# Optimization experiments

Measured on AMD Instinct MI355X. Metric: run time of the kernel, lower is better.

Reference implementation:

```python
import math
import jax, jax.numpy as jnp
from jax import lax

D_MODEL = 1024
BATCH = 4
SEQ = 8192
DEPTH = 2

GRID_W = 64
CTX_LEN = 256
N_BRANCH = 4
BRANCH_WIDTH = 256
POOL_WIDTH = 256
POOL_GROUPS = 4
POOL_GROUP_DIM = POOL_WIDTH // POOL_GROUPS
POOL_WINDOWS = (2, 4, 8, 16)
NA_HEADS = 4
NA_HEAD_DIM = 64
NA_WIDTH = NA_HEADS * NA_HEAD_DIM
NA_ROWS = 8
NA_COLS = 16
DIFF_HEADS = 4
DIFF_HEAD_DIM = 32
DIFF_QK_WIDTH = DIFF_HEADS * 2 * DIFF_HEAD_DIM
DIFF_V_WIDTH = DIFF_HEADS * 2 * DIFF_HEAD_DIM
MLA_HEADS = 4
MLA_NOPE_DIM = 64
MLA_ROPE_DIM = 32
MLA_V_DIM = 64
MLA_Q_RANK = 256
MLA_KV_RANK = 128
FFN_HIDDEN = 2816
N_ADA = 9
ROPE_BASE = 10000.0
Q_BLOCK = 128
NORM_EPS = 1e-6
NEG_INF = -1e30
MIX_SPLITS = (POOL_WIDTH, NA_WIDTH, NA_WIDTH, NA_WIDTH, DIFF_QK_WIDTH, DIFF_QK_WIDTH, DIFF_V_WIDTH, MLA_Q_RANK, MLA_KV_RANK, MLA_ROPE_DIM, N_BRANCH * D_MODEL)
MIX_IN_WIDTH = sum(MIX_SPLITS)


def rmsnorm(x, g):
    xf = x.astype(jnp.float32)
    y = xf * lax.rsqrt(jnp.mean(xf * xf, axis=-1, keepdims=True) + NORM_EPS)
    return (y * g.astype(jnp.float32)).astype(x.dtype)


def modulate(xn, shift, scale):
    return xn * (1 + scale) + shift


def swiglu(x, w_in, w_out):
    a, b = jnp.split(x @ w_in, 2, axis=-1)
    return (jax.nn.silu(a) * b) @ w_out


def split_heads(t, h):
    b, n, _ = t.shape
    return t.reshape(b, n, h, -1).transpose(0, 2, 1, 3)


def merge_heads(t):
    b, h, n, d = t.shape
    return t.transpose(0, 2, 1, 3).reshape(b, n, h * d)


def split_mix(proj):
    points, acc = [], 0
    for w in MIX_SPLITS[:-1]:
        acc += w
        points.append(acc)
    return jnp.split(proj, points, axis=-1)


def rope_tables(n, rot_dim):
    t = jnp.arange(n, dtype=jnp.int32)
    pos = jnp.stack([t // GRID_W, t % GRID_W], axis=0).astype(jnp.float32)
    half = rot_dim // 2
    inv = ROPE_BASE ** (-jnp.arange(0, half, 2, dtype=jnp.float32) / half)
    ang = pos[:, :, None] * inv
    return jnp.cos(ang), jnp.sin(ang)


def apply_axial_rope(x, cos, sin):
    half = x.shape[-1] // 2
    quarter = half // 2
    outs = []
    for a in range(2):
        xa = x[..., a * half:(a + 1) * half].astype(jnp.float32)
        x1, x2 = xa[..., :quarter], xa[..., quarter:]
        outs.append(x1 * cos[a] - x2 * sin[a])
        outs.append(x1 * sin[a] + x2 * cos[a])
    return jnp.concatenate(outs, axis=-1).astype(x.dtype)


def sweep_query_blocks(fn, q, axis):
    n = q.shape[axis]
    nb = n // Q_BLOCK
    qb = q.reshape(q.shape[:axis] + (nb, Q_BLOCK) + q.shape[axis + 1:])
    qb = jnp.moveaxis(qb, axis, 0)
    out = lax.map(fn, qb)
    out = jnp.moveaxis(out, 0, 2)
    return out.reshape(out.shape[:2] + (n, out.shape[-1]))


def softmax_attend(q, k, v, scale):
    s = jnp.einsum('bhqd,bhkd->bhqk', q, k).astype(jnp.float32) * scale
    p = jax.nn.softmax(s, axis=-1).astype(v.dtype)
    return jnp.einsum('bhqk,bhkd->bhqd', p, v)


def centred_mean_minus_self(u, w):
    n = u.shape[1]
    cs = jnp.cumsum(u.astype(jnp.float32), axis=1)
    cs = jnp.pad(cs, ((0, 0), (1, 0), (0, 0)))
    i = jnp.arange(n)
    lo = jnp.clip(i - w // 2, 0, n)
    hi = jnp.clip(i - w // 2 + w, 0, n)
    cnt = (hi - lo).astype(jnp.float32)
    mean = (cs[:, hi] - cs[:, lo]) / cnt[None, :, None]
    return mean.astype(u.dtype) - u


def pool_mixer(u, w_grp, scale):
    b, n, _ = u.shape
    ug = u.reshape(b, n, POOL_GROUPS, POOL_GROUP_DIM)
    pooled = jnp.stack([centred_mean_minus_self(ug[:, :, g], w) for g, w in enumerate(POOL_WINDOWS)], axis=2)
    y = jnp.einsum('bngc,gce->bnge', pooled, w_grp).reshape(b, n, POOL_WIDTH)
    return y * scale


def neighbourhood_attention(q, k, v, kc, vc, rpb):
    b, h, n, dh = q.shape
    rows = n // GRID_W
    kr = min(NA_ROWS, rows)
    scale = dh ** -0.5
    r = jnp.arange(rows)
    key_rows = jnp.clip(r - kr // 2, 0, rows - kr)[:, None] + jnp.arange(kr)[None, :]
    j = jnp.arange(GRID_W)
    col_start = jnp.clip(j - NA_COLS // 2, 0, GRID_W - NA_COLS)
    col_ok = (j[None, :] >= col_start[:, None]) & (j[None, :] < col_start[:, None] + NA_COLS)
    dr = key_rows - r[:, None]
    dc = jnp.clip(j[None, :] - j[:, None] + NA_COLS - 1, 0, 2 * NA_COLS - 2)
    bias = jnp.take(rpb[:, dr + NA_ROWS - 1], dc, axis=-1).astype(jnp.float32)
    bias = jnp.where(col_ok, bias, NEG_INF).transpose(0, 1, 3, 2, 4)
    qg = q.reshape(b, h, rows, GRID_W, dh)
    kg = k.reshape(b, h, rows, GRID_W, dh)[:, :, key_rows]
    vg = v.reshape(b, h, rows, GRID_W, dh)[:, :, key_rows]
    s_loc = jnp.einsum('bhrqd,bhrikd->bhrqik', qg, kg).astype(jnp.float32) * scale + bias[None]
    s_ctx = jnp.einsum('bhrqd,bhld->bhrql', qg, kc).astype(jnp.float32) * scale
    n_loc = kr * GRID_W
    s = jnp.concatenate([s_loc.reshape(b, h, rows, GRID_W, n_loc), s_ctx], axis=-1)
    p = jax.nn.softmax(s, axis=-1).astype(v.dtype)
    p_loc = p[..., :n_loc].reshape(b, h, rows, GRID_W, kr, GRID_W)
    out = jnp.einsum('bhrqik,bhrikd->bhrqd', p_loc, vg) + jnp.einsum('bhrql,bhld->bhrqd', p[..., n_loc:], vc)
    return out.reshape(b, h, n, dh)


def diff_heads(t):
    b, n, _ = t.shape
    return t.reshape(b, n, DIFF_HEADS, 2, DIFF_HEAD_DIM).transpose(0, 2, 3, 1, 4)


def diff_attend(q, k, v, lam):
    s = jnp.einsum('bhcqd,bhckd->bhcqk', q, k).astype(jnp.float32) * DIFF_HEAD_DIM ** -0.5
    p = jax.nn.softmax(s, axis=-1)
    w = (p[:, :, 0] - lam * p[:, :, 1]).astype(v.dtype)
    return jnp.einsum('bhqk,bhke->bhqe', w, v)


def mla_project(qa, kva, kr, lp, rope):
    q = split_heads(rmsnorm(qa, lp['mla_q_norm_g']) @ lp['mla_w_qb'], MLA_HEADS)
    kv = split_heads(rmsnorm(kva, lp['mla_kv_norm_g']) @ lp['mla_w_kvb'], MLA_HEADS)
    q_nope, q_rope = q[..., :MLA_NOPE_DIM], q[..., MLA_NOPE_DIM:]
    k_nope, v = kv[..., :MLA_NOPE_DIM], kv[..., MLA_NOPE_DIM:]
    kr = kr[:, None]
    if rope is not None:
        q_rope = apply_axial_rope(q_rope, *rope)
        kr = apply_axial_rope(kr, *rope)
    q = jnp.concatenate([q_nope, q_rope], axis=-1)
    k = jnp.concatenate([k_nope, jnp.broadcast_to(kr, k_nope.shape[:-1] + (MLA_ROPE_DIM,))], axis=-1)
    return q, k, v


def merge_branches(ys, gate, w_branch, w_out):
    b, n, _ = gate.shape
    g = jax.nn.sigmoid(gate).reshape(b, n, N_BRANCH, D_MODEL)
    merged = g[:, :, 0] * (ys[0] @ w_branch[0])
    for i in range(1, N_BRANCH):
        merged = merged + g[:, :, i] * (ys[i] @ w_branch[i])
    return merged @ w_out


def token_mixing(u, uc, lp, lam_init, rope_diff, rope_mla, ctx_out):
    (a_pool, a_nq, a_nk, a_nv, a_dq, a_dk, a_dv, a_mq, a_mkv, a_mkr, a_gate) = split_mix(u @ lp['mix_w_in'])
    (c_pool, c_nq, c_nk, c_nv, c_dq, c_dk, c_dv, c_mq, c_mkv, c_mkr, c_gate) = split_mix(uc @ lp['mix_w_in'])
    y_pool = pool_mixer(a_pool, lp['pool_w'], lp['pool_scale'])
    nk_c, nv_c = split_heads(c_nk, NA_HEADS), split_heads(c_nv, NA_HEADS)
    y_na = merge_heads(neighbourhood_attention(split_heads(a_nq, NA_HEADS), split_heads(a_nk, NA_HEADS), split_heads(a_nv, NA_HEADS), nk_c, nv_c, lp['na_rpb']))
    dl = lp['diff_lambda'].astype(jnp.float32)
    lam = jnp.exp(jnp.sum(dl[0] * dl[1])) - jnp.exp(jnp.sum(dl[2] * dl[3])) + lam_init
    dq = apply_axial_rope(diff_heads(a_dq), *rope_diff)
    dk = apply_axial_rope(diff_heads(a_dk), *rope_diff)
    dv = split_heads(a_dv, DIFF_HEADS)
    dq_c, dk_c, dv_c = diff_heads(c_dq), diff_heads(c_dk), split_heads(c_dv, DIFF_HEADS)
    dk_all = jnp.concatenate([dk, dk_c], axis=3)
    dv_all = jnp.concatenate([dv, dv_c], axis=2)
    d_out = sweep_query_blocks(lambda qb: diff_attend(qb, dk_all, dv_all, lam), dq, axis=3)
    def diff_post(o):
        return merge_heads(rmsnorm(o, lp['diff_subln_g']) * (1.0 - lam_init))
    y_diff = diff_post(d_out)
    mla_scale = (MLA_NOPE_DIM + MLA_ROPE_DIM) ** -0.5
    mq, mk, mv = mla_project(a_mq, a_mkv, a_mkr, lp, rope_mla)
    mq_c, mk_c, mv_c = mla_project(c_mq, c_mkv, c_mkr, lp, None)
    mk_all = jnp.concatenate([mk, mk_c], axis=2)
    mv_all = jnp.concatenate([mv, mv_c], axis=2)
    y_mla = merge_heads(sweep_query_blocks(lambda qb: softmax_attend(qb, mk_all, mv_all, mla_scale), mq, axis=2))
    y = merge_branches([y_pool, y_na, y_diff, y_mla], a_gate, lp['branch_w_out'], lp['mix_w_out'])
    if not ctx_out:
        return y, None
    yc_pool = pool_mixer(c_pool, lp['pool_w'], lp['pool_scale'])
    yc_na = merge_heads(softmax_attend(split_heads(c_nq, NA_HEADS), nk_c, nv_c, NA_HEAD_DIM ** -0.5))
    yc_diff = diff_post(diff_attend(dq_c, dk_c, dv_c, lam))
    yc_mla = merge_heads(softmax_attend(mq_c, mk_c, mv_c, mla_scale))
    yc = merge_branches([yc_pool, yc_na, yc_diff, yc_mla], c_gate, lp['branch_w_out'], lp['mix_w_out'])
    return y, yc


def trunk_layer(h, hc, ada_lat, ada_ctx, lp, lam_init, rope_diff, rope_mla, ctx_out):
    m = jnp.split(ada_lat[:, None, :], N_ADA, axis=-1)
    mc = jnp.split(ada_ctx[None, :], N_ADA, axis=-1)

    def ffn_update(t, mod, sub, ffn_idx):
        tn = modulate(rmsnorm(t, lp['norm_g'][sub]), mod[3 * sub], mod[3 * sub + 1])
        return t + 0.5 * mod[3 * sub + 2] * swiglu(tn, lp['ffn_w_in'][ffn_idx], lp['ffn_w_out'][ffn_idx])

    h = ffn_update(h, m, 0, 0)
    hc = ffn_update(hc, mc, 0, 0)
    u = modulate(rmsnorm(h, lp['norm_g'][1]), m[3], m[4])
    uc = modulate(rmsnorm(hc, lp['norm_g'][1]), mc[3], mc[4])
    y, yc = token_mixing(u, uc, lp, lam_init, rope_diff, rope_mla, ctx_out)
    h = h + m[5] * y
    h = ffn_update(h, m, 2, 1)
    if ctx_out:
        hc = hc + mc[5] * yc
        hc = ffn_update(hc, mc, 2, 1)
    return h, hc


def setup_inputs(seed: int = 0) -> dict:
    key = jax.random.key(seed)
# ... rest of the reference not shown
```

## Files before the change

kernel.hip:

```cpp
#include <hip/hip_runtime.h>
#include <hip/hip_cooperative_groups.h>
#include <cstdio>
namespace cg = cooperative_groups;

#define LAS __attribute__((address_space(3)))
typedef unsigned short bf16_t;
typedef short bf16x8 __attribute__((ext_vector_type(8)));
typedef short s16x4 __attribute__((ext_vector_type(4)));
typedef float f32x4 __attribute__((ext_vector_type(4)));
typedef float f32x16 __attribute__((ext_vector_type(16)));
typedef unsigned u32x4 __attribute__((ext_vector_type(4)));
typedef unsigned u32x2 __attribute__((ext_vector_type(2)));

#ifndef PROBE_MASK
#define PROBE_MASK 0
#endif
#ifndef N_LAUNCH_MODE
#define N_LAUNCH_MODE 1
#endif

constexpr int RL = 32768, RA = 33792, FH = 2816;
constexpr int PJW = 2304;
constexpr int C_NQ = 256, C_NK = 512, C_NV = 768, C_DQ = 1024, C_DK = 1280, C_DV = 1536, C_MQ = 1792, C_MKV = 2048, C_MKR = 2176;
constexpr float LOG2E = 1.4426950408889634f;
// ... 349 lines not shown
                    if (cg0 < 384) {
                        const float rs = RSTD[row * 2];
#pragma unroll
                        for (int n = 0; n < 2; ++n)
#pragma unroll
                            for (int j = 0; j < 4; ++j) v[4 * n + j] = acc[ai][bj][m][n][j] * rs;
                        const int d0 = cg0 % 96;
                        if (d0 == 64) {
                            const bool lat = row < RL; const int t = row & 8191; const int pos = (fq >> 1) ? (t & 63) : (t >> 6); const bool isx2 = fq & 1;
#pragma unroll
                            for (int e = 0; e < 8; ++e) {
                                const float pr = shflx(v[e], 16);
                                const float2 cs = RT[pos * 8 + e];
                                const float r = isx2 ? (pr * cs.y + v[e] * cs.x) : (v[e] * cs.x - pr * cs.y);
                                v[e] = lat ? r : v[e];
                            }
                        }
                        u32x4 w; w.x = cvt_pk_bf16(v[0], v[1]); w.y = cvt_pk_bf16(v[2], v[3]); w.z = cvt_pk_bf16(v[4], v[5]); w.w = cvt_pk_bf16(v[6], v[7]);
                        *(u32x4*)(MQ + (size_t)row * 384 + cg0 + 8 * fq) = w;
                    } else {
                        const float rs = RSTD[row * 2 + 1];
#pragma unroll
                        for (int n = 0; n < 2; ++n)
#pragma unroll
                            for (int j = 0; j < 4; ++j) v[4 * n + j] = acc[ai][bj][m][n][j] * rs;
                        const int cp = cg0 - 384, hd = cp >> 7, d0 = cp & 127;
                        u32x4 w; w.x = cvt_pk_bf16(v[0], v[1]); w.y = cvt_pk_bf16(v[2], v[3]); w.z = cvt_pk_bf16(v[4], v[5]); w.w = cvt_pk_bf16(v[6], v[7]);
                        if (d0 < 64) *(u32x4*)(MK + (size_t)row * 384 + hd * 96 + d0 + 8 * fq) = w;
                        else *(u32x4*)(MV + (size_t)row * 256 + hd * 64 + (d0 - 64) + 8 * fq) = w;
                    }
                }
        }
    }
};
struct EpiMerge {
    static constexpr bool PERM = true, HOOK = true;
    const unsigned char* G8; bf16_t* MG;
    __device__ __forceinline__ void hook(f32x4 (&acc)[2][2][4][2], const Unit& u, int nb, int wr, int wc, int fr, int fq) const {
        const int row0 = u.pm * 256 + wr * 64 + fr, c0 = u.pn * 256 + wc * 32 + 8 * fq;
#pragma unroll
        for (int ai = 0; ai < 2; ++ai) {
            u32x2 ga[4][2], gb[4][2];
#pragma unroll
            for (int m = 0; m < 4; ++m)
#pragma unroll
                for (int bj = 0; bj < 2; ++bj) { const int row = row0 + ai * 128 + m * 16, c = c0 + bj * 128;
                    ga[m][bj] = *(const u32x2*)(G8 + g8_off(row, (nb - 1) * 1024 + c)); gb[m][bj] = *(const u32x2*)(G8 + g8_off(row, nb * 1024 + c)); }
#pragma unroll
            for (int m = 0; m < 4; ++m)
#pragma unroll
                for (int bj = 0; bj < 2; ++bj)
#pragma unroll
                    for (int e = 0; e < 8; ++e) { const unsigned qa = ((e < 4 ? ga[m][bj].x : ga[m][bj].y) >> (8 * (e & 3))) & 255u, qb = ((e < 4 ? gb[m][bj].x : gb[m][bj].y) >> (8 * (e & 3))) & 255u;
                        acc[ai][bj][m][e >> 2][e & 3] *= ((float)qa + 0.5f) * fast_rcp((float)qb + 0.5f); }
            __builtin_amdgcn_sched_barrier(0);
        }
    }
    __device__ __forceinline__ void operator()(const f32x4 (&acc)[2][2][4][2], const Unit& u, int wr, int wc, int fr, int fq) const {
        const int row0 = u.pm * 256 + wr * 64 + fr, c0 = u.pn * 256 + wc * 32 + 8 * fq;
#pragma unroll
        for (int ai = 0; ai < 2; ++ai) {
            u32x2 gq[4][2];
#pragma unroll
            for (int m = 0; m < 4; ++m)
#pragma unroll
                for (int bj = 0; bj < 2; ++bj) gq[m][bj] = *(const u32x2*)(G8 + g8_off(row0 + ai * 128 + m * 16, 3 * 1024 + c0 + bj * 128));
#pragma unroll
            for (int m = 0; m < 4; ++m)
#pragma unroll
                for (int bj = 0; bj < 2; ++bj) {
                    const int row = row0 + ai * 128 + m * 16, c = c0 + bj * 128;
                    float v[8];
#pragma unroll
                    for (int e = 0; e < 8; ++e) { const unsigned q = ((e < 4 ? gq[m][bj].x : gq[m][bj].y) >> (8 * (e & 3))) & 255u; v[e] = ((float)q + 0.5f) * (1.0f / 256.0f) * acc[ai][bj][m][e >> 2][e & 3]; }
                    u32x4 w; w.x = cvt_pk_bf16(v[0], v[1]); w.y = cvt_pk_bf16(v[2], v[3]); w.z = cvt_pk_bf16(v[4], v[5]); w.w = cvt_pk_bf16(v[6], v[7]);
                    *(u32x4*)(MG + (size_t)row * 1024 + c) = w;
                }
            __builtin_amdgcn_sched_barrier(0);
        }
    }
};

template <class F>
__device__ __forceinline__ void wt_rows64(bf16_t* dst, int K, F srcval, int ldd = 0) {
    if (ldd == 0) ldd = K;
    const int tid_ = opaque_tid(); const int nl = tid_ & 63, kq = tid_ >> 6;
    for (int k0 = kq * 8; k0 < K; k0 += 64) {
        float v[8];
#pragma unroll
        for (int j = 0; j < 8; ++j) v[j] = srcval(nl, k0 + j);
        u32x4 w; w.x = cvt_pk_bf16(v[0], v[1]); w.y = cvt_pk_bf16(v[2], v[3]); w.z = cvt_pk_bf16(v[4], v[5]); w.w = cvt_pk_bf16(v[6], v[7]);
        *(u32x4*)(dst + (size_t)nl * ldd + k0) = w;
    }
}

__device__ void layer_prep_phase(PK p, int l, LAS unsigned char* lds) {
    unsigned char* ws = p->ws;
    const int nW = 404, nItems = nW + (l == 0 ? 288 + 1 : 0);
    for (int it = opaque_bid(); it < nItems; it += opaque_gdim()) {
        if (it < 176) {
            const int f = it / 88, j = it % 88; const float* src = p->ffn_w_in + ((size_t)(l * 2 + f) * 1024) * 5632;
            bf16_t* dst = (bf16_t*)(ws + OFF_W1) + ((size_t)f * 5632 + j * 64) * 1024;
            wt_rows64(dst, 1024, [&](int nl, int k) { const int np = j * 64 + nl, pn = np >> 8, wi = np & 255; const int col = wi < 128 ? pn * 128 + wi : FH + pn * 128 + (wi - 128); return src[(size_t)k * 5632 + col]; });
        } else if (it < 208) {
            const int q = it - 176, f = q / 16, j = q % 16; const float* src = p->ffn_w_out + ((size_t)(l * 2 + f) * FH) * 1024;
            bf16_t* dst = (bf16_t*)(ws + OFF_W2) + ((size_t)f * 1024 + j * 64) * FH;
            wt_rows64(dst, FH, [&](int nl, int k) { return src[(size_t)k * 1024 + j * 64 + nl]; });
        } else if (it < 308) {
            const int j = it - 208; const float* src = p->mix_w_in + (size_t)l * 1024 * 6304;
            bf16_t* dst = (bf16_t*)(ws + OFF_WM) + (size_t)j * 64 * 1024;
            wt_rows64(dst, 1024, [&](int nl, int k) { const int np = j * 64 + nl; const int col = np < 2208 ? np : (np < 2304 ? -1 : np - 96); return col < 0 ? 0.f : src[(size_t)k * 6304 + col]; });
        } else if (it < 324) {
            const int j = it - 308; const float* src = p->mix_w_out + (size_t)l * 1024 * 1024;
            bf16_t* dst = (bf16_t*)(ws + OFF_WO) + (size_t)j * 64 * 1024;
            wt_rows64(dst, 1024, [&](int nl, int k) { return src[(size_t)k * 1024 + j * 64 + nl]; });
        } else if (it < 372) {
            const int q = it - 324, bi = 1 + q / 16, j = q % 16; const float* src = p->branch_w_out + ((size_t)(l * 4 + bi) * 256) * 1024;
            bf16_t* dst = (bf16_t*)(ws + OFF_WB) + (size_t)j * 64 * 1024 + bi * 256;
            wt_rows64(dst, 256, [&](int nl, int k) { return src[(size_t)k * 1024 + j * 64 + nl]; }, 1024);
        } else if (it < 388) {
            const int j = it - 372; const float* wb = p->branch_w_out + ((size_t)(l * 4) * 256) * 1024; const float* pw = p->pool_w + (size_t)l * 4 * 64 * 64; const float* ps = p->pool_scale + l * 256;
            bf16_t* dst = (bf16_t*)(ws + OFF_WB) + (size_t)j * 64 * 1024;
            wt_rows64(dst, 256, [&](int nl, int k) { const int gI = k >> 6, n = j * 64 + nl; const float* pr = pw + (size_t)k * 64; float s = 0.f;
                for (int e = 0; e < 64; ++e) s += pr[e] * ps[gI * 64 + e] * wb[(size_t)(gI * 64 + e) * 1024 + n]; return s; }, 1024);
        } else if (it < 404) {
            const int j = it - 388; const float* wq = p->mla_w_qb + (size_t)l * 256 * 384; const float* wk = p->mla_w_kvb + (size_t)l * 128 * 512;
            const float* gq = p->mla_q_norm_g + l * 256; const float* gk = p->mla_kv_norm_g + l * 128;
            bf16_t* dst = (bf16_t*)(ws + OFF_WL) + (size_t)j * 64 * 384;
            wt_rows64(dst, 384, [&](int nl, int k) { const int n = j * 64 + nl;
                if (n < 384) return k < 256 ? gq[k] * wq[(size_t)k * 384 + n] : 0.f;
                if (n < 896) return k >= 256 ? gk[k - 256] * wk[(size_t)(k - 256) * 512 + (n - 384)] : 0.f;
                return 0.f; });
        } else if (it < 404 + 288) {
            const int q = it - 404, ll = q / 144, cb = q % 144;
            LAS float* sc = (LAS float*)lds;
            LAS float* red = (LAS float*)(lds + 5 * 1024 * 4);
            __syncthreads();
            for (int i = opaque_tid(); i < 5 * 1024; i += 512) { const int r = i >> 10, k = i & 1023; const float cv = r < 4 ? p->c[r * 1024 + k] : p->c_ctx[k]; sc[i] = cv * sigmoidf_(cv); }
            __syncthreads();
            const int jl = opaque_tid() & 63, kg = opaque_tid() >> 6; const int col = cb * 64 + jl;
            const float* wsrc = p->ada_w + (size_t)ll * 1024 * 9216 + col;
            float a0 = 0.f, a1 = 0.f, a2 = 0.f, a3 = 0.f, a4 = 0.f;
            for (int k = kg * 128; k < kg * 128 + 128; ++k) { const float wv = wsrc[(size_t)k * 9216]; a0 += sc[k] * wv; a1 += sc[1024 + k] * wv; a2 += sc[2048 + k] * wv; a3 += sc[3072 + k] * wv; a4 += sc[4096 + k] * wv; }
            red[(kg * 5 + 0) * 64 + jl] = a0; red[(kg * 5 + 1) * 64 + jl] = a1; red[(kg * 5 + 2) * 64 + jl] = a2; red[(kg * 5 + 3) * 64 + jl] = a3; red[(kg * 5 + 4) * 64 + jl] = a4;
            __syncthreads();
            if (opaque_tid() < 320) { const int r = opaque_tid() >> 6; float s = p->ada_b[ll * 9216 + col];
                for (int q2 = 0; q2 < 8; ++q2) s += red[(q2 * 5 + r) * 64 + jl];
                ((float*)(ws + OFF_MOD))[(size_t)(ll * 5 + r) * 9216 + col] = s; }
        } else {
            for (int i = opaque_tid(); i < 1024; i += 512) { const int pos = i >> 3, fi = i & 7; const float inv = exp2f(-(float)fi * 0.125f * 13.287712379549449f); const float ang = (float)pos * inv;
                ((float2*)(ws + OFF_ROPE))[i] = make_float2(cosf(ang), sinf(ang)); }
        }
    }
}

__device__ void norm_mod_phase(const float* srcL, const float* srcC, float* cpyL, float* cpyC, const float* g, const float* mod, bf16_t* TN, int nrows, const float* pb, int nsl) {
    const int tid_ = opaque_tid(); const int lane = tid_ & 63, gw = opaque_bid() * 8 + (tid_ >> 6), nw = opaque_gdim() * 8;
    for (int row = gw; row < nrows; row += nw) {
        const bool lat = row < RL;
        const float* sp = lat ? srcL + (size_t)row * 1024 : srcC + (size_t)(row - RL) * 1024;
        const float* mp = mod + (lat ? (row >> 13) : 4) * 9216;
        f32x4 v[4]; float ss = 0.f;
#pragma unroll
        for (int j = 0; j < 4; ++j) v[j] = *(const f32x4*)(sp + 256 * j + 4 * lane);
        if (!lat && nsl > 0) {
            for (int sl = 0; sl < nsl; ++sl) { const float* pp = pb + ((size_t)sl * 1024 + (row - RL)) * 1024;
#pragma unroll
                for (int j = 0; j < 4; ++j) v[j] += *(const f32x4*)(pp + 256 * j + 4 * lane); }
            float* wp = (float*)sp;
#pragma unroll
            for (int j = 0; j < 4; ++j) *(f32x4*)(wp + 256 * j + 4 * lane) = v[j];
        }
#pragma unroll
        for (int j = 0; j < 4; ++j) ss += v[j][0] * v[j][0] + v[j][1] * v[j][1] + v[j][2] * v[j][2] + v[j][3] * v[j][3];
        if (cpyL) { float* cp = lat ? cpyL + (size_t)row * 1024 : cpyC + (size_t)(row - RL) * 1024;
#pragma unroll
            for (int j = 0; j < 4; ++j) *(f32x4*)(cp + 256 * j + 4 * lane) = v[j]; }
        ss = wave_sum(ss);
        const float rstd = rsqrtf(ss * (1.0f / 1024.0f) + NEPS);
#pragma unroll
        for (int j = 0; j < 4; ++j) {
            const int col = 256 * j + 4 * lane;
            const f32x4 gg = *(const f32x4*)(g + col), sh = *(const f32x4*)(mp + col), sc = *(const f32x4*)(mp + 1024 + col);
            float o[4];
#pragma unroll
            for (int e = 0; e < 4; ++e) o[e] = (v[j][e] * rstd * gg[e]) * (1.0f + sc[e]) + sh[e];
            u32x2 w; w.x = cvt_pk_bf16(o[0], o[1]); w.y = cvt_pk_bf16(o[2], o[3]);
            *(u32x2*)(TN + (size_t)row * 1024 + col) = w;
        }
    }
}
__device__ void final_norm_phase(float* H, const float* g) {
    const int tid_ = opaque_tid(); const int lane = tid_ & 63, gw = opaque_bid() * 8 + (tid_ >> 6), nw = opaque_gdim() * 8;
    for (int row = gw; row < RL; row += nw) {
        float* sp = H + (size_t)row * 1024; f32x4 v[4]; float ss = 0.f;
#pragma unroll
        for (int j = 0; j < 4; ++j) { v[j] = *(const f32x4*)(sp + 256 * j + 4 * lane); ss += v[j][0] * v[j][0] + v[j][1] * v[j][1] + v[j][2] * v[j][2] + v[j][3] * v[j][3]; }
        ss = wave_sum(ss);
        const float rstd = rsqrtf(ss * (1.0f / 1024.0f) + NEPS);
#pragma unroll
        for (int j = 0; j < 4; ++j) { const f32x4 gg = *(const f32x4*)(g + 256 * j + 4 * lane); *(f32x4*)(sp + 256 * j + 4 * lane) = v[j] * rstd * gg; }
    }
}

__device__ void prep_phase(PK p) {
    unsigned char* ws = p->ws;
    bf16_t* PJ = (bf16_t*)(ws + OFF_B); bf16_t* YB = (bf16_t*)(ws + OFF_A); bf16_t* MK = (bf16_t*)(ws + OFF_MK); float* RSTD = (float*)(ws + OFF_RSTD);
    const float2* RT = (const float2*)(ws + OFF_ROPE);
    const int tid_ = opaque_tid(); const int lane = tid_ & 63, gw = opaque_bid() * 8 + (tid_ >> 6), nw = opaque_gdim() * 8;
    for (int row = gw; row < RA; row += nw) {
        const bool lat = row < RL;
        int t, n; if (lat) { t = row & 8191; n = 8192; } else { t = (row - RL) & 255; n = 256; }
        const int sbase = row - t;
        bf16_t* prow = PJ + (size_t)row * PJW;
        {
// ... 22 lines not shown
#pragma unroll
                for (int i = 0; i < 8; ++i) { const float2 cs = RT[pos * 8 + i]; const float o1 = x1[i] * cs.x - x2[i] * cs.y, o2 = x1[i] * cs.y + x2[i] * cs.x; x1[i] = o1; x2[i] = o2; } }
            u32x4 w0, w1; w0.x = cvt_pk_bf16(x1[0], x1[1]); w0.y = cvt_pk_bf16(x1[2], x1[3]); w0.z = cvt_pk_bf16(x1[4], x1[5]); w0.w = cvt_pk_bf16(x1[6], x1[7]);
            w1.x = cvt_pk_bf16(x2[0], x2[1]); w1.y = cvt_pk_bf16(x2[2], x2[3]); w1.z = cvt_pk_bf16(x2[4], x2[5]); w1.w = cvt_pk_bf16(x2[6], x2[7]);
            if (iskr) {
#pragma unroll
                for (int hh = 0; hh < 4; ++hh) { bf16_t* kp = MK + (size_t)row * 384 + hh * 96 + 64 + a * 16; *(u32x4*)kp = w0; *(u32x4*)(kp + 8) = w1; }
            } else if (lat) { *(u32x4*)ep = w0; *(u32x4*)(ep + 8) = w1; }
        }
    }
}

#define MFMA32(a, b, c) __builtin_amdgcn_mfma_f32_32x32x16_bf16((a), (b), (c), 0, 0, 0)
typedef float f32x2 __attribute__((ext_vector_type(2)));
template <int MODE>
__device__ __forceinline__ void attn_item(PK p, int l, LAS unsigned char* lds, int b, int h, int qb, bool ctxq, float lam, float lam_init) {
    constexpr int NCOMP = (MODE == 1) ? 2 : 1, NKS = (MODE == 0) ? 4 : ((MODE == 1) ? 2 : 6), KW = NCOMP * NKS * 16, KCH = KW / 8, KSTR = KW * 2 + 16, VSTR = 192;
    constexpr int KBUF = 64 * KSTR, VBUF = 64 * VSTR, BUFSZ = KBUF + VBUF, BIAS_OFF = 3 * BUFSZ;
    constexpr bool STAG = (MODE != 0);
    const int tid = opaque_tid(), w = tid >> 6, lane = tid & 63, g = lane >> 5, l32 = lane & 31;
    unsigned char* ws = p->ws;
    const bf16_t* PJ = (const bf16_t*)(ws + OFF_B);
    const bf16_t *Qp, *Kp, *Vp; int ldq, ldk, ldv, outoff; float scale;
    if (MODE == 0) { Qp = PJ + C_NQ + 64 * h; Kp = PJ + C_NK + 64 * h; Vp = PJ + C_NV + 64 * h; ldq = ldk = ldv = PJW; outoff = 256 + 64 * h; scale = 0.125f; }
    else if (MODE == 1) { Qp = PJ + C_DQ + 64 * h; Kp = PJ + C_DK + 64 * h; Vp = PJ + C_DV + 64 * h; ldq = ldk = ldv = PJW; outoff = 512 + 64 * h; scale = 0.17677669529663687f; }
    else { Qp = (const bf16_t*)(ws + OFF_D) + 96 * h; Kp = (const bf16_t*)(ws + OFF_MK) + 96 * h; Vp = (const bf16_t*)(ws + OFF_MV) + 64 * h; ldq = ldk = 384; ldv = 256; outoff = 768 + 64 * h; scale = 0.10206207261596575f; }
    const float cs = scale * LOG2E;
    int qrow0, loc0, nloc;
    if (ctxq) { qrow0 = RL + b * 256; loc0 = 0; nloc = 0; }
    else { qrow0 = b * 8192 + qb * 256;
        if (MODE == 0) { const int r0 = qb * 4; loc0 = clampi(r0 - 4, 0, 120); nloc = clampi(r0 - 1, 0, 120) + 8 - loc0; } else { loc0 = 0; nloc = 128; } }
    const int nt = nloc + 4;
    const bool nabias = (MODE == 0) && !ctxq;
    const bool late = STAG && (w >= 4);
    const int rw = qb * 4 + (w >> 1), sw = clampi(rw - 4, 0, 120);
    const int jq = 32 * (w & 1) + l32, cst = clampi(jq - 8, 0, 48);
    if (nabias && tid < 465) ((LAS float*)(lds + BIAS_OFF))[tid] = p->na_rpb[(size_t)(l * 4 + h) * 465 + tid] * LOG2E;

    const size_t qrow = (size_t)qrow0 + 32 * w + l32;
    bf16x8 qf[NCOMP * NKS];
#pragma unroll
    for (int i = 0; i < NCOMP * NKS; ++i) {
        const u32x4 raw = *(const u32x4*)(Qp + qrow * ldq + 16 * i + 8 * g);
        u32x4 sc4; sc4.x = cvt_pk_bf16(bf_lo(raw.x) * cs, bf_hi(raw.x) * cs); sc4.y = cvt_pk_bf16(bf_lo(raw.y) * cs, bf_hi(raw.y) * cs);
        sc4.z = cvt_pk_bf16(bf_lo(raw.z) * cs, bf_hi(raw.z) * cs); sc4.w = cvt_pk_bf16(bf_lo(raw.w) * cs, bf_hi(raw.w) * cs);
        qf[i] = __builtin_bit_cast(bf16x8, sc4);
    }

    const int kr0 = tid / KCH, kc0 = tid % KCH, kr1 = (tid + 512) / KCH, kc1 = (tid + 512) % KCH, vr = tid >> 3, vc = tid & 7;
    const bool hask1 = (KCH == 12) && (tid < 256);
    u32x4 rk0, rk1 = (u32x4){0u, 0u, 0u, 0u}, rv;
#define TILE_ROW(t) ((t) < nloc ? (b * 8192 + 64 * (loc0 + (t))) : (RL + b * 256 + 64 * ((t) - nloc)))
#define LOAD_TILE(t) do { const size_t _tb = (size_t)TILE_ROW(t); rk0 = *(const u32x4*)(Kp + (_tb + kr0) * ldk + kc0 * 8); \
        if (hask1) rk1 = *(const u32x4*)(Kp + (_tb + kr1) * ldk + kc1 * 8); rv = *(const u32x4*)(Vp + (_tb + vr) * ldv + vc * 8); } while (0)
#define STORE_TILE(buf) do { LAS unsigned char* _kb = lds + (buf) * BUFSZ; *(LAS u32x4*)(_kb + kr0 * KSTR + kc0 * 16) = rk0; \
        if (hask1) *(LAS u32x4*)(_kb + kr1 * KSTR + kc1 * 16) = rk1; *(LAS u32x4*)(_kb + KBUF + vr * VSTR + vc * 16) = rv; } while (0)

    float mrun[NCOMP], lsum[NCOMP]; f32x16 O[NCOMP][2];
#pragma unroll
    for (int c = 0; c < NCOMP; ++c) { mrun[c] = -1e30f; lsum[c] = 0.f;
#pragma unroll
        for (int dt = 0; dt < 2; ++dt)
#pragma unroll
            for (int r = 0; r < 16; ++r) O[c][dt][r] = 0.f; }
    bf16x8 P[NCOMP][2][2];
#pragma unroll
    for (int c = 0; c < NCOMP; ++c)
#pragma unroll
        for (int kt = 0; kt < 2; ++kt)
#pragma unroll
            for (int s2 = 0; s2 < 2; ++s2) P[c][kt][s2] = (bf16x8){0, 0, 0, 0, 0, 0, 0, 0};

    LOAD_TILE(0); STORE_TILE(0); __syncthreads();
    const int koff = l32 * KSTR + g * 16;
    const int i16 = lane & 15, tq = i16 >> 2, tp = i16 & 3, blk = (lane >> 4) & 1;
    const int voff = (4 * g + tq) * VSTR + (16 * blk + 4 * tp) * 2;
#define PV_TILE(buf) do { LAS unsigned char* _vb = lds + (buf) * BUFSZ + KBUF + voff; \
        _Pragma("unroll") for (int kt = 0; kt < 2; ++kt) { bf16x8 vf[2][2]; \
            _Pragma("unroll") for (int s2 = 0; s2 < 2; ++s2) _Pragma("unroll") for (int dt = 0; dt < 2; ++dt) { LAS unsigned char* vp = _vb + (32 * kt + 16 * s2) * VSTR + dt * 64; \
                const s16x4 lo = __builtin_amdgcn_ds_read_tr16_b64_v4i16((LAS s16x4*)vp); const s16x4 hi = __builtin_amdgcn_ds_read_tr16_b64_v4i16((LAS s16x4*)(vp + 8 * VSTR)); \
                vf[s2][dt] = __builtin_shufflevector(lo, hi, 0, 1, 2, 3, 4, 5, 6, 7); } \
            _Pragma("unroll") for (int s2 = 0; s2 < 2; ++s2) _Pragma("unroll") for (int dt = 0; dt < 2; ++dt) _Pragma("unroll") for (int c = 0; c < NCOMP; ++c) O[c][dt] = MFMA32(vf[s2][dt], P[c][kt][s2], O[c][dt]); } } while (0)

    bool pend = false; int pbuf = 0, cbuf = 0;
    for (int t = 0; t < nt; ++t) {
        const bool more = (t + 1 < nt);
        if (more) LOAD_TILE(t + 1);
        bool active = true; int krow = 0;
        if (nabias && t < nloc) { krow = loc0 + t; active = (krow >= sw) && (krow < sw + 8); }
        if (active) {
            LAS unsigned char* Kb = lds + cbuf * BUFSZ + koff;
            f32x16 S[NCOMP][2];
#pragma unroll
            for (int c = 0; c < NCOMP; ++c)
#pragma unroll
                for (int kt = 0; kt < 2; ++kt) {
                    bf16x8 kf[NKS];
#pragma unroll
                    for (int ks = 0; ks < NKS; ++ks) kf[ks] = *(const LAS bf16x8*)(Kb + kt * 32 * KSTR + (c * NKS + ks) * 32);
#pragma unroll
                    for (int r = 0; r < 16; ++r) S[c][kt][r] = 0.f;
#pragma unroll
                    for (int ks = 0; ks < NKS; ++ks) S[c][kt] = MFMA32(kf[ks], qf[c * NKS + ks], S[c][kt]);
                }
            if (STAG && late && pend) PV_TILE(pbuf);
#pragma unroll
            for (int c = 0; c < NCOMP; ++c) {
                float mx = -1e30f;
                if (nabias && t < nloc) {
                    const LAS float* bt = (const LAS float*)(lds + BIAS_OFF) + (krow - rw + 7) * 31;
#pragma unroll
                    for (int kt = 0; kt < 2; ++kt)
#pragma unroll
                        for (int r = 0; r < 16; ++r) { const int jk = 32 * kt + (r & 3) + 8 * (r >> 2) + 4 * g; const bool ok = (jk >= cst) && (jk < cst + 16);
                            const float bv = bt[clampi(jk - jq + 15, 0, 30)]; const float xv = ok ? (S[c][kt][r] + bv) : -1e30f; S[c][kt][r] = xv; mx = fmaxf(mx, xv); }
                } else {
#pragma unroll
                    for (int kt = 0; kt < 2; ++kt)
#pragma unroll
                        for (int r = 0; r < 16; r += 2) mx = fmaxf(fmaxf(mx, S[c][kt][r]), S[c][kt][r + 1]);
                }
                mx = fmaxf(mx, shflx(mx, 32));
                const float mnew = fmaxf(mrun[c], mx);
                if (__any(mnew > mrun[c])) {
                    const float alpha = fast_exp2(mrun[c] - mnew); lsum[c] *= alpha;
#pragma unroll
                    for (int dt = 0; dt < 2; ++dt) O[c][dt] *= alpha;
                    mrun[c] = mnew;
                }
                f32x2 rs2 = (f32x2){0.f, 0.f}; const f32x2 m2 = (f32x2){mnew, mnew};
#pragma unroll
                for (int kt = 0; kt < 2; ++kt)
#pragma unroll
                    for (int r = 0; r < 16; r += 2) { const f32x2 d = (f32x2){S[c][kt][r], S[c][kt][r + 1]} - m2; S[c][kt][r] = d.x; S[c][kt][r + 1] = d.y; }
#pragma unroll
                for (int kt = 0; kt < 2; ++kt)
#pragma unroll
                    for (int r = 0; r < 16; ++r) S[c][kt][r] = fast_exp2(S[c][kt][r]);
#pragma unroll
                for (int kt = 0; kt < 2; ++kt)
#pragma unroll
                    for (int s2 = 0; s2 < 2; ++s2) { u32x4 pk;
#pragma unroll
                        for (int e = 0; e < 4; ++e) { const f32x2 ev = (f32x2){S[c][kt][8 * s2 + 2 * e], S[c][kt][8 * s2 + 2 * e + 1]}; rs2 += ev; pk[e] = cvt_pk_bf16(ev.x, ev.y); }
                        P[c][kt][s2] = __builtin_bit_cast(bf16x8, pk); }
                lsum[c] += rs2.x + rs2.y;
            }
            if (!(STAG && late)) PV_TILE(cbuf); else { pend = true; pbuf = cbuf; }
        }
        const int nbuf = (cbuf == 2) ? 0 : cbuf + 1;
        if (more) STORE_TILE(nbuf);
        __syncthreads();
        cbuf = nbuf;
    }
    if (STAG && late && pend) PV_TILE(pbuf);
#undef PV_TILE
#undef TILE_ROW
#undef LOAD_TILE
#undef STORE_TILE
    float inv[NCOMP];
#pragma unroll
    for (int c = 0; c < NCOMP; ++c) { const float lt = lsum[c] + shflx(lsum[c], 32); inv[c] = 1.0f / lt; }
    bf16_t* op = (bf16_t*)(ws + OFF_A) + qrow * 1024 + outoff;
    if (MODE == 1) {
        const float li1 = lam * inv[NCOMP - 1]; float ss = 0.f;
#pragma unroll
        for (int dt = 0; dt < 2; ++dt)
#pragma unroll
            for (int r = 0; r < 16; ++r) { const float o = O[0][dt][r] * inv[0] - li1 * O[NCOMP - 1][dt][r]; O[0][dt][r] = o; ss += o * o; }
        ss += shflx(ss, 32);
        const float rstd = rsqrtf(ss * (1.0f / 64.0f) + NEPS) * (1.0f - lam_init);
        const float* sg = p->diff_subln_g + l * 64;
#pragma unroll
        for (int dt = 0; dt < 2; ++dt)
#pragma unroll
            for (int rq = 0; rq < 4; ++rq) { const int dv = 32 * dt + 8 * rq + 4 * g; const f32x4 gg = *(const f32x4*)(sg + dv);
                u32x2 wv; wv.x = cvt_pk_bf16(O[0][dt][4 * rq] * rstd * gg[0], O[0][dt][4 * rq + 1] * rstd * gg[1]); wv.y = cvt_pk_bf16(O[0][dt][4 * rq + 2] * rstd * gg[2], O[0][dt][4 * rq + 3] * rstd * gg[3]);
                *(u32x2*)(op + dv) = wv; }
    } else {
#pragma unroll
        for (int dt = 0; dt < 2; ++dt)
#pragma unroll
            for (int rq = 0; rq < 4; ++rq) { const int dv = 32 * dt + 8 * rq + 4 * g;
                u32x2 wv; wv.x = cvt_pk_bf16(O[0][dt][4 * rq] * inv[0], O[0][dt][4 * rq + 1] * inv[0]); wv.y = cvt_pk_bf16(O[0][dt][4 * rq + 2] * inv[0], O[0][dt][4 * rq + 3] * inv[0]);
                *(u32x2*)(op + dv) = wv; }
    }
    __syncthreads();
}

__device__ void attn_phase(PK p, int l, LAS unsigned char* lds) {
    const float lam_init = (l == 0) ? 0.2f : 0.35550906759502f;
    const float* dl = p->diff_lambda + l * 128;
    float d01 = 0.f, d23 = 0.f;
    for (int i = 0; i < 32; ++i) { d01 += dl[i] * dl[32 + i]; d23 += dl[64 + i] * dl[96 + i]; }
    const float lam = expf(d01) - expf(d23) + lam_init;
    const int nItems = 1536 + (l == 0 ? 48 : 0);
    for (int it = opaque_bid(); it < nItems; it += opaque_gdim()) {
        if (it < 1536) {
            const int ty = it >> 9, idx = it & 511, b = idx >> 7, h = (idx >> 5) & 3, qb = idx & 31;
            if (ty == 0) attn_item<1>(p, l, lds, b, h, qb, false, lam, lam_init);
            else if (ty == 1) attn_item<2>(p, l, lds, b, h, qb, false, lam, lam_init);
            else attn_item<0>(p, l, lds, b, h, qb, false, lam, lam_init);
        } else {
            const int idx = it - 1536, ty = idx >> 4, b = (idx >> 2) & 3, h = idx & 3;
            if (ty == 0) attn_item<1>(p, l, lds, b, h, 0, true, lam, lam_init);
            else if (ty == 1) attn_item<2>(p, l, lds, b, h, 0, true, lam, lam_init);
            else attn_item<0>(p, l, lds, b, h, 0, true, lam, lam_init);
        }
    }
}

constexpr int PH_PER_LAYER = 14, N_PHASES = 2 * PH_PER_LAYER + 1;

__device__ __forceinline__ void run_phase(PK p, int ph, LAS unsigned char* lds, float rcoef) {
    unsigned char* ws = p->ws;
    pg8::StaticOrder S;
    if (ph == N_PHASES - 1) { final_norm_phase(p->out, p->final_norm_g); return; }
    int l = ph / PH_PER_LAYER; const int q = ph % PH_PER_LAYER;
#define OPQL asm volatile("" : "+s"(l))
#define HC ((float*)(ws + OFF_HC))
#define MOD ((const float*)(ws + OFF_MOD) + (size_t)l * 5 * 9216)
#define TN ((bf16_t*)(ws + OFF_A))
#define HID ((bf16_t*)(ws + OFF_B))
#define Mlate ((l == 0) ? RA : RL)
    switch (q) {
    case 0: OPQL; layer_prep_phase(p, l, lds); break;
    case 1: OPQL; if (l == 0) norm_mod_phase(p->x, p->ctx, p->out, HC, p->norm_g + (l * 3 + 0) * 1024, MOD, TN, RA, nullptr, 0);
            else norm_mod_phase(p->out, HC, nullptr, nullptr, p->norm_g + (l * 3 + 0) * 1024, MOD, TN, RA, (const float*)(ws + OFF_PB), 11); break;
    case 2: case 12: { OPQL; const int f = (q == 2) ? 0 : 1; const int M = (q == 2) ? RA : Mlate;
        pg8::Gemm g{TN, (const bf16_t*)(ws + OFF_W1) + (size_t)f * 5632 * 1024, M, 5632, 1024, 1024, 1024}; S.init(M, 5632, opaque_gdim(), opaque_bid());
        EpiSwiglu E{HID}; pg8::gemm_phase(lds, g, S, E); } break;
    case 4: OPQL; norm_mod_phase(p->out, HC, nullptr, nullptr, p->norm_g + (l * 3 + 1) * 1024, MOD + 3 * 1024, TN, RA, (const float*)(ws + OFF_PB), 11); break;
    case 5: { OPQL; pg8::Gemm g{TN, (const bf16_t*)(ws + OFF_WM), RA, 6400, 1024, 1024, 1024}; S.init(RA, 6400, opaque_gdim(), opaque_bid());
        EpiPJ E{(bf16_t*)(ws + OFF_B), ws + OFF_C}; pg8::gemm_phase(lds, g, S, E); } break;
    case 6: prep_phase(p); break;
    case 7: { OPQL; pg8::Gemm g{(const bf16_t*)(ws + OFF_B) + C_MQ, (const bf16_t*)(ws + OFF_WL), RA, 1024, 384, PJW, 384}; S.init(RA, 1024, opaque_gdim(), opaque_bid());
        EpiMLA E{(bf16_t*)(ws + OFF_D), (bf16_t*)(ws + OFF_MK), (bf16_t*)(ws + OFF_MV), (const float*)(ws + OFF_RSTD), (const float2*)(ws + OFF_ROPE)}; pg8::gemm_phase(lds, g, S, E); } break;
    case 8: OPQL; attn_phase(p, l, lds); break;
    case 9: { OPQL; pg8::Gemm g{(const bf16_t*)(ws + OFF_A), (const bf16_t*)(ws + OFF_WB), Mlate, 1024, 1024, 1024, 1024}; S.init(Mlate, 1024, opaque_gdim(), opaque_bid());
        EpiMerge E{ws + OFF_C, (bf16_t*)(ws + OFF_D)}; pg8::gemm_phase(lds, g, S, E); } break;
    case 3: case 13: case 10: { OPQL;
        const bool isout = (q == 10); const int f = (q == 13) ? 1 : 0;
        const bf16_t* A = isout ? (const bf16_t*)(ws + OFF_D) : (const bf16_t*)HID;
        const bf16_t* Bt = isout ? (const bf16_t*)(ws + OFF_WO) : (const bf16_t*)(ws + OFF_W2) + (size_t)f * 1024 * FH;
        const int K = isout ? 1024 : FH;
        const float* gate = MOD + (isout ? 5 : (q == 3 ? 2 : 8)) * 1024;
        const float coef = (isout ? 1.0f : 0.5f) * rcoef;
        const bool withctx = (q == 3) || (l == 0);
        { pg8::Gemm g{A, Bt, RL, 1024, K, K, K}; S.init(RL, 1024, opaque_gdim(), opaque_bid());
          EpiResid E{p->out, HC, gate, coef}; pg8::gemm_phase(lds, g, S, E); }
        if (withctx) {
            const int nsu = 16 * (K / 256);
            for (int su = opaque_bid(); su < nsu; su += opaque_gdim()) {
                const int ks = su >> 4, pmn = su & 15;
                pg8::SingleUnit SU; SU.pm = 128 + (pmn >> 2); SU.pn = pmn & 3; SU.has = true;
                pg8::Gemm g2{A + ks * 256, Bt + ks * 256, RA, 1024, 256, K, K};
                EpiPartial E2{(float*)(ws + OFF_PB) + (size_t)ks * 1024 * 1024, gate + 4 * 9216, coef}; pg8::gemm_phase(lds, g2, SU, E2);
            }
        }
    } break;
    case 11: OPQL; norm_mod_phase(p->out, HC, nullptr, nullptr, p->norm_g + (l * 3 + 2) * 1024, MOD + 6 * 1024, TN, Mlate, (const float*)(ws + OFF_PB), 4); break;
    }
#undef OPQL
#undef HC
#undef MOD
#undef TN
#undef HID
#undef Mlate
}

__global__ void __launch_bounds__(512, 2) fwd_megakernel(Params p) {
    extern __shared__ __attribute__((aligned(16))) unsigned char shm[];
    LAS unsigned char* lds = (LAS unsigned char*)shm;
#if N_LAUNCH_MODE == 1
    cg::grid_group grid = cg::this_grid();
    const int ph_lo = p.ph_lo, ph_hi = p.ph_hi;
    volatile LAS unsigned* st = (volatile LAS unsigned*)(lds + pg8::STAGE_BYTES);
    unsigned* bar = (unsigned*)(p.ws + OFF_BAR);
    if (opaque_tid() < 4) st[opaque_tid()] = 0u;
    if (opaque_bid() == 0) for (int i = opaque_tid(); i < XCD_BAR_WORDS; i += 512) bar[i] = 0u;
    __syncthreads();
    for (int ph = ph_lo; ph < ph_hi; ++ph) {
// ... 43 lines not shown
```

Before: 7.277 ms.

## Split weight-prep items along K, interleave PV per component, remap attention item order

The weight transpose/convert work in the layer prep phase is split into many smaller K-range items (1648 instead of 404), so the persistent grid gets finer-grained load balancing. In the attention inner loop the P·V MFMAs are issued per component right after that component's softmax, instead of after all components, which lets matrix work overlap with exp work. Attention work items are also reordered so consecutive blocks take different (batch, head) pairs and query blocks are spread out, which may change cache locality and tail balance. Finer prep items add loop overhead and re-evaluate index math.

Measured after the change: 7.191 ms. About the same (-1.2%).

```diff
diff --git a/kernel.hip b/kernel.hip
--- a/kernel.hip
+++ b/kernel.hip
@@ -455,10 +455,11 @@
 };
 
 template <class F>
-__device__ __forceinline__ void wt_rows64(bf16_t* dst, int K, F srcval, int ldd = 0) {
+__device__ __forceinline__ void wt_rows64(bf16_t* dst, int K, F srcval, int ldd, int kbeg, int kend) {
     if (ldd == 0) ldd = K;
+    if (kend > K) kend = K;
     const int tid_ = opaque_tid(); const int nl = tid_ & 63, kq = tid_ >> 6;
-    for (int k0 = kq * 8; k0 < K; k0 += 64) {
+    for (int k0 = kbeg + kq * 8; k0 < kend; k0 += 64) {
         float v[8];
 #pragma unroll
         for (int j = 0; j < 8; ++j) v[j] = srcval(nl, k0 + j);
@@ -469,33 +470,42 @@
 
 __device__ void layer_prep_phase(PK p, int l, LAS unsigned char* lds) {
     unsigned char* ws = p->ws;
-    const int nW = 404, nItems = nW + (l == 0 ? 288 + 1 : 0);
-    for (int it = opaque_bid(); it < nItems; it += opaque_gdim()) {
+    const int nW = 1648, nItems = nW + (l == 0 ? 288 + 1 : 0);
+    for (int it2 = opaque_bid(); it2 < nItems; it2 += opaque_gdim()) {
+        int it, kbeg = 0, kend = 1 << 30;
+        if (it2 < 704) { it = it2 >> 2; kbeg = (it2 & 3) * 256; kend = kbeg + 256; }
+        else if (it2 < 1056) { const int q = it2 - 704; it = 176 + q / 11; kbeg = (q % 11) * 256; kend = kbeg + 256; }
+        else if (it2 < 1456) { const int q = it2 - 1056; it = 208 + (q >> 2); kbeg = (q & 3) * 256; kend = kbeg + 256; }
+        else if (it2 < 1520) { const int q = it2 - 1456; it = 308 + (q >> 2); kbeg = (q & 3) * 256; kend = kbeg + 256; }
+        else if (it2 < 1568) { it = 324 + (it2 - 1520); }
+        else if (it2 < 1632) { const int q = it2 - 1568; it = 372 + (q >> 2); kbeg = (q & 3) * 64; kend = kbeg + 64; }
+        else if (it2 < 1648) { it = 388 + (it2 - 1632); }
+        else it = 404 + (it2 - 1648);
         if (it < 176) {
             const int f = it / 88, j = it % 88; const float* src = p->ffn_w_in + ((size_t)(l * 2 + f) * 1024) * 5632;
             bf16_t* dst = (bf16_t*)(ws + OFF_W1) + ((size_t)f * 5632 + j * 64) * 1024;
-            wt_rows64(dst, 1024, [&](int nl, int k) { const int np = j * 64 + nl, pn = np >> 8, wi = np & 255; const int col = wi < 128 ? pn * 128 + wi : FH + pn * 128 + (wi - 128); return src[(size_t)k * 5632 + col]; });
+            wt_rows64(dst, 1024, [&](int nl, int k) { const int np = j * 64 + nl, pn = np >> 8, wi = np & 255; const int col = wi < 128 ? pn * 128 + wi : FH + pn * 128 + (wi - 128); return src[(size_t)k * 5632 + col]; }, 0, kbeg, kend);
         } else if (it < 208) {
             const int q = it - 176, f = q / 16, j = q % 16; const float* src = p->ffn_w_out + ((size_t)(l * 2 + f) * FH) * 1024;
             bf16_t* dst = (bf16_t*)(ws + OFF_W2) + ((size_t)f * 1024 + j * 64) * FH;
-            wt_rows64(dst, FH, [&](int nl, int k) { return src[(size_t)k * 1024 + j * 64 + nl]; });
+            wt_rows64(dst, FH, [&](int nl, int k) { return src[(size_t)k * 1024 + j * 64 + nl]; }, 0, kbeg, kend);
         } else if (it < 308) {
             const int j = it - 208; const float* src = p->mix_w_in + (size_t)l * 1024 * 6304;
             bf16_t* dst = (bf16_t*)(ws + OFF_WM) + (size_t)j * 64 * 1024;
-            wt_rows64(dst, 1024, [&](int nl, int k) { const int np = j * 64 + nl; const int col = np < 2208 ? np : (np < 2304 ? -1 : np - 96); return col < 0 ? 0.f : src[(size_t)k * 6304 + col]; });
+            wt_rows64(dst, 1024, [&](int nl, int k) { const int np = j * 64 + nl; const int col = np < 2208 ? np : (np < 2304 ? -1 : np - 96); return col < 0 ? 0.f : src[(size_t)k * 6304 + col]; }, 0, kbeg, kend);
         } else if (it < 324) {
             const int j = it - 308; const float* src = p->mix_w_out + (size_t)l * 1024 * 1024;
             bf16_t* dst = (bf16_t*)(ws + OFF_WO) + (size_t)j * 64 * 1024;
-            wt_rows64(dst, 1024, [&](int nl, int k) { return src[(size_t)k * 1024 + j * 64 + nl]; });
+            wt_rows64(dst, 1024, [&](int nl, int k) { return src[(size_t)k * 1024 + j * 64 + nl]; }, 0, kbeg, kend);
         } else if (it < 372) {
             const int q = it - 324, bi = 1 + q / 16, j = q % 16; const float* src = p->branch_w_out + ((size_t)(l * 4 + bi) * 256) * 1024;
             bf16_t* dst = (bf16_t*)(ws + OFF_WB) + (size_t)j * 64 * 1024 + bi * 256;
-            wt_rows64(dst, 256, [&](int nl, int k) { return src[(size_t)k * 1024 + j * 64 + nl]; }, 1024);
+            wt_rows64(dst, 256, [&](int nl, int k) { return src[(size_t)k * 1024 + j * 64 + nl]; }, 1024, kbeg, kend);
         } else if (it < 388) {
             const int j = it - 372; const float* wb = p->branch_w_out + ((size_t)(l * 4) * 256) * 1024; const float* pw = p->pool_w + (size_t)l * 4 * 64 * 64; const float* ps = p->pool_scale + l * 256;
             bf16_t* dst = (bf16_t*)(ws + OFF_WB) + (size_t)j * 64 * 1024;
             wt_rows64(dst, 256, [&](int nl, int k) { const int gI = k >> 6, n = j * 64 + nl; const float* pr = pw + (size_t)k * 64; float s = 0.f;
-                for (int e = 0; e < 64; ++e) s += pr[e] * ps[gI * 64 + e] * wb[(size_t)(gI * 64 + e) * 1024 + n]; return s; }, 1024);
+                for (int e = 0; e < 64; ++e) s += pr[e] * ps[gI * 64 + e] * wb[(size_t)(gI * 64 + e) * 1024 + n]; return s; }, 1024, kbeg, kend);
         } else if (it < 404) {
             const int j = it - 388; const float* wq = p->mla_w_qb + (size_t)l * 256 * 384; const float* wk = p->mla_w_kvb + (size_t)l * 128 * 512;
             const float* gq = p->mla_q_norm_g + l * 256; const float* gk = p->mla_kv_norm_g + l * 128;
@@ -503,7 +513,7 @@
             wt_rows64(dst, 384, [&](int nl, int k) { const int n = j * 64 + nl;
                 if (n < 384) return k < 256 ? gq[k] * wq[(size_t)k * 384 + n] : 0.f;
                 if (n < 896) return k >= 256 ? gk[k - 256] * wk[(size_t)(k - 256) * 512 + (n - 384)] : 0.f;
-                return 0.f; });
+                return 0.f; }, 0, kbeg, kend);
         } else if (it < 404 + 288) {
             const int q = it - 404, ll = q / 144, cb = q % 144;
             LAS float* sc = (LAS float*)lds;
@@ -692,6 +702,12 @@
                 vf[s2][dt] = __builtin_shufflevector(lo, hi, 0, 1, 2, 3, 4, 5, 6, 7); } \
             _Pragma("unroll") for (int s2 = 0; s2 < 2; ++s2) _Pragma("unroll") for (int dt = 0; dt < 2; ++dt) _Pragma("unroll") for (int c = 0; c < NCOMP; ++c) O[c][dt] = MFMA32(vf[s2][dt], P[c][kt][s2], O[c][dt]); } } while (0)
 
+#define PV_TILE_C(buf, cc) do { LAS unsigned char* _vb = lds + (buf) * BUFSZ + KBUF + voff; \
+        _Pragma("unroll") for (int kt = 0; kt < 2; ++kt) { bf16x8 vf[2][2]; \
+            _Pragma("unroll") for (int s2 = 0; s2 < 2; ++s2) _Pragma("unroll") for (int dt = 0; dt < 2; ++dt) { LAS unsigned char* vp = _vb + (32 * kt + 16 * s2) * VSTR + dt * 64; \
+                const s16x4 lo = __builtin_amdgcn_ds_read_tr16_b64_v4i16((LAS s16x4*)vp); const s16x4 hi = __builtin_amdgcn_ds_read_tr16_b64_v4i16((LAS s16x4*)(vp + 8 * VSTR)); \
+                vf[s2][dt] = __builtin_shufflevector(lo, hi, 0, 1, 2, 3, 4, 5, 6, 7); } \
+            _Pragma("unroll") for (int s2 = 0; s2 < 2; ++s2) _Pragma("unroll") for (int dt = 0; dt < 2; ++dt) O[cc][dt] = MFMA32(vf[s2][dt], P[cc][kt][s2], O[cc][dt]); } } while (0)
     bool pend = false; int pbuf = 0, cbuf = 0;
     for (int t = 0; t < nt; ++t) {
         const bool more = (t + 1 < nt);
@@ -755,8 +771,9 @@
                         for (int e = 0; e < 4; ++e) { const f32x2 ev = (f32x2){S[c][kt][8 * s2 + 2 * e], S[c][kt][8 * s2 + 2 * e + 1]}; rs2 += ev; pk[e] = cvt_pk_bf16(ev.x, ev.y); }
                         P[c][kt][s2] = __builtin_bit_cast(bf16x8, pk); }
                 lsum[c] += rs2.x + rs2.y;
+                if (!(STAG && late)) PV_TILE_C(cbuf, c);
             }
-            if (!(STAG && late)) PV_TILE(cbuf); else { pend = true; pbuf = cbuf; }
+            if (STAG && late) { pend = true; pbuf = cbuf; }
         }
         const int nbuf = (cbuf == 2) ? 0 : cbuf + 1;
         if (more) STORE_TILE(nbuf);
@@ -765,6 +782,7 @@
     }
     if (STAG && late && pend) PV_TILE(pbuf);
 #undef PV_TILE
+#undef PV_TILE_C
 #undef TILE_ROW
 #undef LOAD_TILE
 #undef STORE_TILE
@@ -807,7 +825,7 @@
     const int nItems = 1536 + (l == 0 ? 48 : 0);
     for (int it = opaque_bid(); it < nItems; it += opaque_gdim()) {
         if (it < 1536) {
-            const int ty = it >> 9, idx = it & 511, b = idx >> 7, h = (idx >> 5) & 3, qb = idx & 31;
+            const int ty = it >> 9, idx = it & 511, bh = ((idx & 7) << 1) | (idx >> 8), b = bh >> 2, h = bh & 3, qb = (idx >> 3) & 31;
             if (ty == 0) attn_item<1>(p, l, lds, b, h, qb, false, lam, lam_init);
             else if (ty == 1) attn_item<2>(p, l, lds, b, h, qb, false, lam, lam_init);
             else attn_item<0>(p, l, lds, b, h, qb, false, lam, lam_init);
```
